# Performance work log

Measured on AMD Instinct MI355X. Metric: run time of the kernel, lower is better.

The kernel has to match this reference:

```python
"""One inference step (DEPTH layers) of a hybrid chunk-causal streaming encoder.

Per layer: h = RMSNorm(x); ONE combined input projection h @ w_in whose columns are split among
  * head group A (Conformer convolution module, 512 channels): GLU -> causal depthwise conv (width 31)
    -> LayerNorm over channels -> swish
  * head group B (differential attention, 4 heads, q/k head dim 64 per map, value dim 128):
    softmax(q1 k1^T + bias) - lambda * softmax(q2 k2^T + bias) over the block-causal chunk mask,
    T5 relative-position bias (32 buckets, table shared by all layers), per-head RMSNorm * (1 - lambda_init)
  outputs concatenated over groups -> ONE output projection -> residual add;
then h2 = RMSNorm(x); PEER product-key single-neuron expert retrieval (16384 experts, 8 heads, top-16)
-> residual add. A final RMSNorm closes the trunk.

Inputs:
  x_prompt   (BATCH, SEQ, D_MODEL)            first SEQ frames of BATCH new streams (positions 0..SEQ-1)
  x_sample   (DEC_BATCH, DEC_SEQ, D_MODEL)    next frames of DEC_BATCH running streams (positions PAST_LEN..)
  cache_k    (DEPTH, DEC_BATCH, PAST_LEN, N_HEADS, 2, HEAD_DIM)  cached k1/k2 rows
  cache_v    (DEPTH, DEC_BATCH, PAST_LEN, N_HEADS, V_DIM)        cached value rows
  state_conv (DEPTH, DEC_BATCH, CONV_WIDTH-1, C_CONV)            last GLU outputs feeding the depthwise conv
  + weights.
Returns the tuple
  (y_prompt  (BATCH, SEQ, D_MODEL),
   y_sample  (DEC_BATCH, DEC_SEQ, D_MODEL),
   k_prompt  (DEPTH, BATCH, SEQ, N_HEADS, 2, HEAD_DIM),
   v_prompt  (DEPTH, BATCH, SEQ, N_HEADS, V_DIM),
   conv_prompt (DEPTH, BATCH, CONV_WIDTH-1, C_CONV),
   k_sample  (DEPTH, DEC_BATCH, DEC_SEQ, N_HEADS, 2, HEAD_DIM),
   v_sample  (DEPTH, DEC_BATCH, DEC_SEQ, N_HEADS, V_DIM),
   conv_sample (DEPTH, DEC_BATCH, CONV_WIDTH-1, C_CONV)).
"""
import math
import jax, jax.numpy as jnp
from jax import lax

D_MODEL = 1024
BATCH = 16
SEQ = 2048
DEPTH = 1
DEC_BATCH = 8
DEC_SEQ = 64
PAST_LEN = 2048

CHUNK = 64
D_MIX = D_MODEL
C_CONV = D_MIX // 2
CONV_WIDTH = 31
N_HEADS = 4
HEAD_DIM = (D_MIX - C_CONV) // (2 * N_HEADS)
V_DIM = 2 * HEAD_DIM
QK_WIDTH = N_HEADS * 2 * HEAD_DIM
ATTN_WIDTH = N_HEADS * V_DIM
D_IN = 2 * C_CONV + 2 * QK_WIDTH + ATTN_WIDTH
N_BUCKETS = 32
MAX_DISTANCE = 128
Q_BLOCK = 128
N_KEYS = 128
N_EXPERTS = N_KEYS * N_KEYS
R_HEADS = 8
TOPK = 16
D_QUERY = 256
D_HALF = D_QUERY // 2
PEER_BLOCK = 128
EPS = 1e-6
NEG = -1e30


def _lambda_init(layer):
    return 0.8 - 0.6 * math.exp(-0.3 * layer)


def _rmsnorm(x, g):
    xf = x.astype(jnp.float32)
    y = xf * lax.rsqrt(jnp.mean(xf * xf, axis=-1, keepdims=True) + EPS)
    return (y * g.astype(jnp.float32)).astype(x.dtype)


def _rel_bucket(rel):
    nb = N_BUCKETS // 2
    max_exact = nb // 2
    ret = jnp.where(rel > 0, nb, 0)
    n = jnp.abs(rel)
    nf = jnp.maximum(n, 1).astype(jnp.float32)
    large = max_exact + (jnp.log(nf / max_exact) / math.log(MAX_DISTANCE / max_exact)
                         * (nb - max_exact)).astype(jnp.int32)
    large = jnp.minimum(large, nb - 1)
    return ret + jnp.where(n < max_exact, n, large)


def _project(x, g_mix, w_in):
    B, S, _ = x.shape
    z = _rmsnorm(x, g_mix) @ w_in
    glu_in, q, k, v = jnp.split(z, [2 * C_CONV, 2 * C_CONV + QK_WIDTH, 2 * C_CONV + 2 * QK_WIDTH], axis=-1)
    a = glu_in[..., :C_CONV] * jax.nn.sigmoid(glu_in[..., C_CONV:])
    q = q.reshape(B, S, N_HEADS, 2, HEAD_DIM)
    k = k.reshape(B, S, N_HEADS, 2, HEAD_DIM)
    v = v.reshape(B, S, N_HEADS, V_DIM)
    return a, q, k, v


def _conv_branch(a, left, conv_w, conv_b, ln_g, ln_b):
    padded = jnp.concatenate([left, a], axis=1)
    y = lax.conv_general_dilated(padded, conv_w[:, None, :], window_strides=(1,), padding='VALID',
                                 dimension_numbers=('NWC', 'WIO', 'NWC'), feature_group_count=C_CONV)
    yf = (y + conv_b).astype(jnp.float32)
    mu = jnp.mean(yf, axis=-1, keepdims=True)
    var = jnp.mean((yf - mu) ** 2, axis=-1, keepdims=True)
    yn = (yf - mu) * lax.rsqrt(var + EPS) * ln_g.astype(jnp.float32) + ln_b.astype(jnp.float32)
    return jax.nn.silu(yn).astype(a.dtype), padded[:, -(CONV_WIDTH - 1):]


def _diff_attn(q, k, v, q_pos, k_pos, rel_bias, lam):
    logits = jnp.einsum('bqhmd,bkhmd->bhmqk', q, k).astype(jnp.float32) * (HEAD_DIM ** -0.5)
    bias = jnp.moveaxis(rel_bias[_rel_bucket(k_pos[None, :] - q_pos[:, None])].astype(jnp.float32), -1, 0)
    logits = logits + bias[None, :, None]
    mask = (k_pos[None, :] // CHUNK) <= (q_pos[:, None] // CHUNK)
    p = jax.nn.softmax(jnp.where(mask, logits, NEG), axis=-1)
    attn = p[:, :, 0] - lam * p[:, :, 1]
    return jnp.einsum('bhqk,bkhe->bqhe', attn.astype(v.dtype), v)


def _subln(o, g, lambda_init):
    of = o.astype(jnp.float32)
    y = of * lax.rsqrt(jnp.mean(of * of, axis=-1, keepdims=True) + EPS) * g.astype(jnp.float32)
    y = y * (1.0 - lambda_init)
    B, S = o.shape[:2]
    return y.reshape(B, S, ATTN_WIDTH).astype(o.dtype)


def _peer(h, w_query, sub_keys, peer_u, peer_v):
    B, S, D = h.shape
    T = B * S
    n_blk = -(-T // PEER_BLOCK)
    flat = jnp.pad(h.reshape(T, D), ((0, n_blk * PEER_BLOCK - T), (0, 0))).reshape(n_blk, PEER_BLOCK, D)

    def one_block(xb):
        q = (xb @ w_query).reshape(PEER_BLOCK, R_HEADS, 2, D_HALF)
        s = jnp.einsum('trpd,rpnd->trpn', q, sub_keys).astype(jnp.float32)
        s_top, i_top = lax.top_k(s, TOPK)
        cand = s_top[:, :, 0, :, None] + s_top[:, :, 1, None, :]
        cand_idx = i_top[:, :, 0, :, None] * N_KEYS + i_top[:, :, 1, None, :]
        best, pos = lax.top_k(cand.reshape(PEER_BLOCK, R_HEADS, TOPK * TOPK), TOPK)
        idx = jnp.take_along_axis(cand_idx.reshape(PEER_BLOCK, R_HEADS, TOPK * TOPK), pos, axis=-1)
        gate = jax.nn.softmax(best, axis=-1)
        act = jax.nn.gelu(jnp.einsum('trkd,td->trk', peer_u[idx], xb).astype(jnp.float32), approximate=False)
        coef = (gate * act).astype(xb.dtype)
        return jnp.einsum('trk,trkd->td', coef, peer_v[idx])

    out = lax.map(one_block, flat)
    return out.reshape(n_blk * PEER_BLOCK, D)[:T].reshape(B, S, D)


def setup_inputs(seed: int = 0) -> dict:
    key = jax.random.key(seed)
    ks = jax.random.split(key, 24)
    nrm = lambda k, shape, s: jax.random.normal(k, shape, jnp.float32) * s
    return {
        "x_prompt": nrm(ks[0], (BATCH, SEQ, D_MODEL), 1.0),
        "x_sample": nrm(ks[1], (DEC_BATCH, DEC_SEQ, D_MODEL), 1.0),
        "cache_k": nrm(ks[2], (DEPTH, DEC_BATCH, PAST_LEN, N_HEADS, 2, HEAD_DIM), 1.0),
        "cache_v": nrm(ks[3], (DEPTH, DEC_BATCH, PAST_LEN, N_HEADS, V_DIM), 1.0),
        "state_conv": nrm(ks[4], (DEPTH, DEC_BATCH, CONV_WIDTH - 1, C_CONV), 0.5),
        "g_mix": 1.0 + nrm(ks[5], (DEPTH, D_MODEL), 0.02),
        "w_in": nrm(ks[6], (DEPTH, D_MODEL, D_IN), D_MODEL ** -0.5),
        "conv_w": nrm(ks[7], (DEPTH, CONV_WIDTH, C_CONV), CONV_WIDTH ** -0.5),
        "conv_b": nrm(ks[8], (DEPTH, C_CONV), 0.02),
        "conv_ln_g": 1.0 + nrm(ks[9], (DEPTH, C_CONV), 0.02),
        "conv_ln_b": nrm(ks[10], (DEPTH, C_CONV), 0.02),
        "lambda_q1": nrm(ks[11], (DEPTH, HEAD_DIM), 0.1),
        "lambda_k1": nrm(ks[12], (DEPTH, HEAD_DIM), 0.1),
        "lambda_q2": nrm(ks[13], (DEPTH, HEAD_DIM), 0.1),
        "lambda_k2": nrm(ks[14], (DEPTH, HEAD_DIM), 0.1),
        "subln_g": 1.0 + nrm(ks[15], (DEPTH, V_DIM), 0.02),
        "rel_bias": nrm(ks[16], (N_BUCKETS, N_HEADS), 0.5),
        "w_out": nrm(ks[17], (DEPTH, D_MIX, D_MODEL), D_MIX ** -0.5),
        "g_ffn": 1.0 + nrm(ks[18], (DEPTH, D_MODEL), 0.02),
        "w_query": nrm(ks[19], (DEPTH, D_MODEL, R_HEADS * D_QUERY), D_MODEL ** -0.5),
        "sub_keys": nrm(ks[20], (DEPTH, R_HEADS, 2, N_KEYS, D_HALF), D_HALF ** -0.5),
        "peer_u": nrm(ks[21], (DEPTH, N_EXPERTS, D_MODEL), D_MODEL ** -0.5),
        "peer_v": nrm(ks[22], (DEPTH, N_EXPERTS, D_MODEL), 0.25),
        "g_final": 1.0 + nrm(ks[23], (D_MODEL,), 0.02),
    }


def reference(x_prompt, x_sample, cache_k, cache_v, state_conv, g_mix, w_in, conv_w, conv_b,
              conv_ln_g, conv_ln_b, lambda_q1, lambda_k1, lambda_q2, lambda_k2, subln_g, rel_bias,
              w_out, g_ffn, w_query, sub_keys, peer_u, peer_v, g_final):
    B, S, _ = x_prompt.shape
    Bd, Sd, _ = x_sample.shape
    past = cache_k.shape[2]
    pos_p = jnp.arange(S, dtype=jnp.int32)
    pos_s = past + jnp.arange(Sd, dtype=jnp.int32)
    pos_all = jnp.arange(past + Sd, dtype=jnp.int32)

    xp, xs = x_prompt, x_sample
    kp_l, vp_l, cp_l, ks_l, vs_l, cs_l = [], [], [], [], [], []
    for l in range(DEPTH):
        lam_init = _lambda_init(l)
        lam = (jnp.exp(jnp.sum(lambda_q1[l].astype(jnp.float32) * lambda_k1[l].astype(jnp.float32)))
               - jnp.exp(jnp.sum(lambda_q2[l].astype(jnp.float32) * lambda_k2[l].astype(jnp.float32)))
               + lam_init)

        a_p, q_p, k_p, v_p = _project(xp, g_mix[l], w_in[l])
        zero_left = jnp.zeros((B, CONV_WIDTH - 1, C_CONV), a_p.dtype)
        conv_p, tail_p = _conv_branch(a_p, zero_left, conv_w[l], conv_b[l], conv_ln_g[l], conv_ln_b[l])
        outs = []
        for start in range(0, S, Q_BLOCK):
            stop = start + Q_BLOCK
            outs.append(_diff_attn(q_p[:, start:stop], k_p[:, :stop], v_p[:, :stop],
                                   pos_p[start:stop], pos_p[:stop], rel_bias, lam))
        att_p = _subln(jnp.concatenate(outs, axis=1), subln_g[l], lam_init)
        xp = xp + jnp.concatenate([conv_p, att_p], axis=-1) @ w_out[l]
        xp = xp + _peer(_rmsnorm(xp, g_ffn[l]), w_query[l], sub_keys[l], peer_u[l], peer_v[l])

        a_s, q_s, k_s, v_s = _project(xs, g_mix[l], w_in[l])
        conv_s, tail_s = _conv_branch(a_s, state_conv[l], conv_w[l], conv_b[l], conv_ln_g[l], conv_ln_b[l])
        keys = jnp.concatenate([cache_k[l], k_s], axis=1)
        vals = jnp.concatenate([cache_v[l], v_s], axis=1)
        att_s = _subln(_diff_attn(q_s, keys, vals, pos_s, pos_all, rel_bias, lam), subln_g[l], lam_init)
        xs = xs + jnp.concatenate([conv_s, att_s], axis=-1) @ w_out[l]
        xs = xs + _peer(_rmsnorm(xs, g_ffn[l]), w_query[l], sub_keys[l], peer_u[l], peer_v[l])

        kp_l.append(k_p); vp_l.append(v_p); cp_l.append(tail_p)
        ks_l.append(k_s); vs_l.append(v_s); cs_l.append(tail_s)

    y_prompt = _rmsnorm(xp, g_final)
    y_sample = _rmsnorm(xs, g_final)
    return (y_prompt, y_sample, jnp.stack(kp_l), jnp.stack(vp_l), jnp.stack(cp_l),
            jnp.stack(ks_l), jnp.stack(vs_l), jnp.stack(cs_l))
```

## Files before the change

kernel.hip:

```cpp
#include <hip/hip_runtime.h>
#include <hip/hip_cooperative_groups.h>
#include <cstdio>
#include <cstdint>
#include <cmath>
namespace cg = cooperative_groups;
#define CE_(a, b) do { const float t_ = fmaxf(a, b); b = fminf(a, b); a = t_; } while (0)
#define SORT16_DESC(V, O) do { CE_(V[(O)+0], V[(O)+1]); CE_(V[(O)+2], V[(O)+3]); CE_(V[(O)+0], V[(O)+2]); CE_(V[(O)+1], V[(O)+3]); CE_(V[(O)+1], V[(O)+2]); CE_(V[(O)+4], V[(O)+5]); CE_(V[(O)+6], V[(O)+7]); CE_(V[(O)+4], V[(O)+6]); CE_(V[(O)+5], V[(O)+7]); CE_(V[(O)+5], V[(O)+6]); CE_(V[(O)+0], V[(O)+4]); CE_(V[(O)+2], V[(O)+6]); CE_(V[(O)+2], V[(O)+4]); CE_(V[(O)+1], V[(O)+5]); CE_(V[(O)+3], V[(O)+7]); CE_(V[(O)+3], V[(O)+5]); CE_(V[(O)+1], V[(O)+2]); CE_(V[(O)+3], V[(O)+4]); CE_(V[(O)+5], V[(O)+6]); CE_(V[(O)+8], V[(O)+9]); CE_(V[(O)+10], V[(O)+11]); CE_(V[(O)+8], V[(O)+10]); CE_(V[(O)+9], V[(O)+11]); CE_(V[(O)+9], V[(O)+10]); CE_(V[(O)+12], V[(O)+13]); CE_(V[(O)+14], V[(O)+15]); CE_(V[(O)+12], V[(O)+14]); CE_(V[(O)+13], V[(O)+15]); CE_(V[(O)+13], V[(O)+14]); CE_(V[(O)+8], V[(O)+12]); CE_(V[(O)+10], V[(O)+14]); CE_(V[(O)+10], V[(O)+12]); CE_(V[(O)+9], V[(O)+13]); CE_(V[(O)+11], V[(O)+15]); CE_(V[(O)+11], V[(O)+13]); CE_(V[(O)+9], V[(O)+10]); CE_(V[(O)+11], V[(O)+12]); CE_(V[(O)+13], V[(O)+14]); CE_(V[(O)+0], V[(O)+8]); CE_(V[(O)+4], V[(O)+12]); CE_(V[(O)+4], V[(O)+8]); CE_(V[(O)+2], V[(O)+10]); CE_(V[(O)+6], V[(O)+14]); CE_(V[(O)+6], V[(O)+10]); CE_(V[(O)+2], V[(O)+4]); CE_(V[(O)+6], V[(O)+8]); CE_(V[(O)+10], V[(O)+12]); CE_(V[(O)+1], V[(O)+9]); CE_(V[(O)+5], V[(O)+13]); CE_(V[(O)+5], V[(O)+9]); CE_(V[(O)+3], V[(O)+11]); CE_(V[(O)+7], V[(O)+15]); CE_(V[(O)+7], V[(O)+11]); CE_(V[(O)+3], V[(O)+5]); CE_(V[(O)+7], V[(O)+9]); CE_(V[(O)+11], V[(O)+13]); CE_(V[(O)+1], V[(O)+2]); CE_(V[(O)+3], V[(O)+4]); CE_(V[(O)+5], V[(O)+6]); CE_(V[(O)+7], V[(O)+8]); CE_(V[(O)+9], V[(O)+10]); CE_(V[(O)+11], V[(O)+12]); CE_(V[(O)+13], V[(O)+14]); } while (0)
#define BITONIC16_DESC(V, O) do { CE_(V[(O)+0], V[(O)+8]); CE_(V[(O)+1], V[(O)+9]); CE_(V[(O)+2], V[(O)+10]); CE_(V[(O)+3], V[(O)+11]); CE_(V[(O)+4], V[(O)+12]); CE_(V[(O)+5], V[(O)+13]); CE_(V[(O)+6], V[(O)+14]); CE_(V[(O)+7], V[(O)+15]); CE_(V[(O)+0], V[(O)+4]); CE_(V[(O)+1], V[(O)+5]); CE_(V[(O)+2], V[(O)+6]); CE_(V[(O)+3], V[(O)+7]); CE_(V[(O)+8], V[(O)+12]); CE_(V[(O)+9], V[(O)+13]); CE_(V[(O)+10], V[(O)+14]); CE_(V[(O)+11], V[(O)+15]); CE_(V[(O)+0], V[(O)+2]); CE_(V[(O)+1], V[(O)+3]); CE_(V[(O)+4], V[(O)+6]); CE_(V[(O)+5], V[(O)+7]); CE_(V[(O)+8], V[(O)+10]); CE_(V[(O)+9], V[(O)+11]); CE_(V[(O)+12], V[(O)+14]); CE_(V[(O)+13], V[(O)+15]); CE_(V[(O)+0], V[(O)+1]); CE_(V[(O)+2], V[(O)+3]); CE_(V[(O)+4], V[(O)+5]); CE_(V[(O)+6], V[(O)+7]); CE_(V[(O)+8], V[(O)+9]); CE_(V[(O)+10], V[(O)+11]); CE_(V[(O)+12], V[(O)+13]); CE_(V[(O)+14], V[(O)+15]); } while (0)
namespace pg8 {
#define PG8_LAS __attribute__((address_space(3)))
typedef unsigned short bf16_t;
typedef short bf16x8 __attribute__((ext_vector_type(8)));
typedef float f32x4 __attribute__((ext_vector_type(4)));
typedef unsigned u32x4 __attribute__((ext_vector_type(4)));
constexpr int BM = 256, BK = 64, HALF = 128, HTB = HALF * BK * 2  , STAGE_BYTES = 8 * HTB, NXCD = 8, WGM = 8;

__host__ __device__ __forceinline__ int lds_byte(int r, int c) { const int st = (r >> 4) * 2 + (c >> 5), rr = r & 15, cc = c & 31, ob = rr * 64 + cc * 2; return st * 1024 + (ob ^ (((ob >> 9) & 1) << 5)); }
__host__ __device__ __forceinline__ void stage_rc(int b, int& R, int& C) { const int st = b / 1024, sb = b % 1024, swz = sb ^ (((sb >> 9) & 1) << 5); R = (st >> 1) * 16 + swz / 64; C = (st & 1) * 32 + (swz % 64) / 2; }
__host__ __device__ __forceinline__ int perm32(int rho) { const int n = rho >> 4, i = rho & 15; return 8 * (i >> 2) + 4 * n + (i & 3); }

struct Unit { int pm, pn; };
struct Gemm { const bf16_t* A; const bf16_t* Bt; int M, N, K; };

struct StaticOrder {
// ... 182 lines not shown
constexpr int DIN = 2560;
constexpr int SKV = 2112;
constexpr float EPS = 1e-6f;
constexpr float LOG2E = 1.4426950408889634f;
constexpr float QSCALE = 0.125f * LOG2E;

constexpr long OUT_Y = 0;
constexpr long OUT_KP = 34078720L, OUT_VP = 50855936L, OUT_CONVP = 67633152L, OUT_KS = 67878912L, OUT_VS = 68141056L, OUT_CONVS = 68403200L, OUT_TOTAL = 68526080L;

constexpr size_t MiB = 1u << 20;
constexpr size_t WS_CTL = 0, CTL_BYTES = 1 * MiB;
constexpr size_t WS_WINT = 1 * MiB;
constexpr size_t WS_WOUTT = 6 * MiB;
constexpr size_t WS_WQT = 8 * MiB;
constexpr size_t WS_SK = 12 * MiB;
constexpr size_t WS_PU8 = 16 * MiB;
constexpr size_t WS_PV8 = 32 * MiB;
constexpr size_t WS_SCU = 48 * MiB;
constexpr size_t WS_SCV = 49 * MiB;
constexpr size_t WS_KS = 80 * MiB;
constexpr size_t WS_VS = 97 * MiB;
constexpr size_t WS_H = 114 * MiB;
constexpr size_t WS_A = 179 * MiB;
constexpr size_t WS_Q = 212 * MiB;
constexpr size_t WS_QP = 114 * MiB;
constexpr size_t WS_KP = 245 * MiB;
constexpr size_t WS_VP = 277 * MiB;
constexpr size_t WS_MIX = 309 * MiB;
constexpr size_t WS_H2 = 309 * MiB;
constexpr size_t WS_TK = 375 * MiB;
constexpr size_t WS_IDX = 408 * MiB;
constexpr size_t WS_GATE = 425 * MiB;
constexpr size_t WS_PACT = 114 * MiB;
constexpr size_t WS_COEF = 375 * MiB;
constexpr size_t WS_XG = 442 * MiB;
constexpr size_t WS_SSQ = 507 * MiB;
constexpr size_t WS_RSTD = 510 * MiB;
constexpr size_t WS_END = 511 * MiB;
static_assert(WS_H + (size_t)NT * 1024 * 2 <= WS_A && WS_A + (size_t)NT * 512 * 2 <= WS_Q && WS_Q + (size_t)NT * 512 * 2 <= WS_KP, "R1");
static_assert(WS_QP + (size_t)NT * 2048 * 2 <= WS_KP && WS_KP + (size_t)NP * 512 * 2 <= WS_VP && WS_VP + (size_t)NP * 512 * 2 <= WS_MIX, "ws map");
static_assert(WS_MIX + (size_t)NT * 1024 * 2 <= WS_TK && WS_TK + (size_t)NT * 256 * 4 <= WS_IDX && WS_IDX + (size_t)NT * 128 * 4 <= WS_GATE && WS_GATE + (size_t)NT * 128 * 4 <= WS_END, "ws map 2");
static_assert(WS_KS + (size_t)8 * SKV * 512 * 2 <= WS_VS && WS_VS + (size_t)8 * SKV * 512 * 2 <= WS_H, "ws map 3");

constexpr int RING_BYTES = 131072;
constexpr int BIAS_OFF = RING_BYTES;
constexpr int MISC_OFF = RING_BYTES + 5120;
constexpr int LDS_BYTES = MISC_OFF + 1024;

struct Params {
    const float* in[24];
    float* out;
    unsigned char* ws;
};

__device__ __forceinline__ unsigned cvtpk(float lo, float hi) { return pg8::cvt_pk_bf16(lo, hi); }
__device__ __forceinline__ float bflo(unsigned w) { return __uint_as_float(w << 16); }
__device__ __forceinline__ float bfhi(unsigned w) { return __uint_as_float(w & 0xffff0000u); }
__device__ __forceinline__ float wave_sum(float v) {
#pragma unroll
    for (int o = 1; o < 64; o <<= 1) v += __shfl_xor(v, o);
    return v;
}
typedef float f32x2 __attribute__((ext_vector_type(2)));
#define DPP_ADD(v, ctrl) v += __builtin_bit_cast(float, __builtin_amdgcn_update_dpp(0, __builtin_bit_cast(int, v), ctrl, 0xf, 0xf, true))
__device__ __forceinline__ float rl_f(float v, int l) { return __uint_as_float(__builtin_amdgcn_readlane(__float_as_uint(v), l)); }
__device__ __forceinline__ float wave_total(float v) {
// ... 100 lines not shown
#pragma unroll
                        for (int j = 0; j < 4; ++j) a[n][j] = x[j] / (1.f + __expf(-g[j]));
                    }
                    u32x4 w; w.x = cvt_pk_bf16(a[0][0], a[0][1]); w.y = cvt_pk_bf16(a[0][2], a[0][3]); w.z = cvt_pk_bf16(a[1][0], a[1][1]); w.w = cvt_pk_bf16(a[1][2], a[1][3]);
                    *(u32x4*)(A + (size_t)row * 512 + c) = w;
                    if (toff >= 0) { *(f32x4*)(out + toff + c) = a[0]; *(f32x4*)(out + toff + c + 4) = a[1]; }
                }
        } else {
            const int sec = (pn - 4) >> 1, colbase = ((pn - 4) & 1) * 256;
#pragma unroll
            for (int ai = 0; ai < 2; ++ai)
#pragma unroll
                for (int m = 0; m < 4; ++m) {
                    const int row = row0 + ai * HALF + m * 16;
                    const bool isp = row < NP; const int rr = row - NP;
                    bf16_t* bdst; float* fdst;
                    if (sec == 0) { bdst = Q + (size_t)row * 512; fdst = nullptr; }
                    else if (sec == 1) { bdst = isp ? KP + (size_t)row * 512 : KS + ((size_t)(rr >> 6) * SKV + 2048 + (rr & 63)) * 512; fdst = isp ? out + OUT_KP + (size_t)row * 512 : out + OUT_KS + (size_t)rr * 512; }
                    else { bdst = isp ? VP + (size_t)row * 512 : VS + ((size_t)(rr >> 6) * SKV + 2048 + (rr & 63)) * 512; fdst = isp ? out + OUT_VP + (size_t)row * 512 : out + OUT_VS + (size_t)rr * 512; }
#pragma unroll
                    for (int bj = 0; bj < 2; ++bj) {
                        const int col = colbase + 128 * bj + 32 * wc + 8 * fq;
                        const f32x4 v0 = acc[ai][bj][m][0], v1 = acc[ai][bj][m][1];
                        if (sec == 0) { const f32x4 s0 = v0 * QSCALE, s1 = v1 * QSCALE; u32x4 w; w.x = cvt_pk_bf16(s0[0], s0[1]); w.y = cvt_pk_bf16(s0[2], s0[3]); w.z = cvt_pk_bf16(s1[0], s1[1]); w.w = cvt_pk_bf16(s1[2], s1[3]); *(u32x4*)(bdst + col) = w; }
                        else { u32x4 w; w.x = cvt_pk_bf16(v0[0], v0[1]); w.y = cvt_pk_bf16(v0[2], v0[3]); w.z = cvt_pk_bf16(v1[0], v1[1]); w.w = cvt_pk_bf16(v1[2], v1[3]); *(u32x4*)(bdst + col) = w;
                               __builtin_nontemporal_store(v0, (f32x4*)(fdst + col)); __builtin_nontemporal_store(v1, (f32x4*)(fdst + col + 4)); }
                    }
                }
        }
    }
};
struct EpiRes {
    static constexpr bool PERM = true, AFTER_DRAIN = false;
    const float* xp; const float* xs; float* out; bf16_t* xg; const float* gff; float* ssq;
    __device__ __forceinline__ void operator()(const f32x4 (&acc)[2][2][4][2], const Unit& u, int wr, int wc, int fr, int fq) const {
        const int row0 = u.pm * BM + wr * 64 + fr;
        f32x4 gg[2][2];
#pragma unroll
        for (int bj = 0; bj < 2; ++bj)
#pragma unroll
            for (int n = 0; n < 2; ++n) gg[bj][n] = *(const f32x4*)(gff + u.pn * BM + 128 * bj + 32 * wc + 8 * fq + 4 * n);
#pragma unroll
        for (int ai = 0; ai < 2; ++ai)
#pragma unroll
            for (int m = 0; m < 4; ++m) {
                const int row = row0 + ai * HALF + m * 16;
                const float* xr = row < NP ? xp + (size_t)row * DM : xs + (size_t)(row - NP) * DM;
                float* orow = out + (size_t)row * DM; bf16_t* grow = xg + (size_t)row * DM;
                float sq = 0.f;
#pragma unroll
                for (int bj = 0; bj < 2; ++bj) {
                    const int col = u.pn * BM + 128 * bj + 32 * wc + 8 * fq;
                    const f32x4 v0 = *(const f32x4*)(xr + col) + acc[ai][bj][m][0], v1 = *(const f32x4*)(xr + col + 4) + acc[ai][bj][m][1];
                    *(f32x4*)(orow + col) = v0; *(f32x4*)(orow + col + 4) = v1;
                    const f32x4 h0 = v0 * gg[bj][0], h1 = v1 * gg[bj][1];
                    u32x4 w; w.x = cvt_pk_bf16(h0[0], h0[1]); w.y = cvt_pk_bf16(h0[2], h0[3]); w.z = cvt_pk_bf16(h1[0], h1[1]); w.w = cvt_pk_bf16(h1[2], h1[3]);
                    *(u32x4*)(grow + col) = w;
                    sq += ((v0[0] * v0[0] + v0[1] * v0[1]) + (v0[2] * v0[2] + v0[3] * v0[3])) + ((v1[0] * v1[0] + v1[1] * v1[1]) + (v1[2] * v1[2] + v1[3] * v1[3]));
                }
                sq += __shfl_xor(sq, 16); sq += __shfl_xor(sq, 32);
                if (fq == 0) ssq[(size_t)row * 16 + u.pn * 4 + wc] = sq;
            }
    }
};
}

__device__ __forceinline__ int winrow(int n) { return n < 1024 ? (256 * ((n & 511) >> 7) + 128 * (n >> 9) + (n & 127)) : n; }
template <bool WIN> __device__ __forceinline__ void transpose_item(const float* W, int K, int N, bf16_t* WT, LAS float* scr, int item, int lane) {
    const int nblk = N / 32, kb = item / nblk, nb = item % nblk, k0 = 64 * kb, n0 = 32 * nb;
#pragma unroll 8
    for (int i = 0; i < 32; ++i) { const int kk = 2 * i + (lane >> 5); scr[kk * 33 + (lane & 31)] = W[(size_t)(k0 + kk) * N + n0 + (lane & 31)]; }
    LDS_WAIT();
    const int c = lane & 7;
#pragma unroll
    for (int j = 0; j < 4; ++j) {
        const int n = (lane >> 3) + 8 * j; const LAS float* s = scr + (8 * c) * 33 + n;
        u32x4 o; o.x = cvtpk(s[0 * 33], s[1 * 33]); o.y = cvtpk(s[2 * 33], s[3 * 33]); o.z = cvtpk(s[4 * 33], s[5 * 33]); o.w = cvtpk(s[6 * 33], s[7 * 33]);
        const int dr = WIN ? winrow(n0 + n) : (n0 + n);
        *(u32x4*)(WT + (size_t)dr * K + k0 + 8 * c) = o;
    }
    LDS_WAIT();
}
__device__ __forceinline__ void cvt_stream(const float* src, bf16_t* dst, size_t n8, size_t gt, size_t ngt) {
    for (size_t i = gt; i < n8; i += ngt) {
        const f32x4 a = *(const f32x4*)(src + i * 8), b = *(const f32x4*)(src + i * 8 + 4);
        u32x4 o; o.x = cvtpk(a[0], a[1]); o.y = cvtpk(a[2], a[3]); o.z = cvtpk(b[0], b[1]); o.w = cvtpk(b[2], b[3]);
        *(u32x4*)(dst + i * 8) = o;
// ... 244 lines not shown
    }
    __syncthreads();
    if (active && map == 0) {
        float ss = 0.f;
#pragma unroll
        for (int mt = 0; mt < 4; ++mt)
#pragma unroll
            for (int r = 0; r < 16; ++r) { const float v = o[mt][r] * inv + X[(mt * 16 + r) * 64 + lane]; o[mt][r] = v; ss += v * v; }
        ss += __shfl_xor(ss, 32);
        const float rsn = 0.8f / sqrtf(ss * (1.f / 128.f) + EPS);
        bf16_t* orow = MIX + (size_t)(qrow0 + 32 * rg + r32) * 1024 + 512 + h * 128;
        const float* sg = p.in[15];
#pragma unroll
        for (int mt = 0; mt < 4; ++mt)
#pragma unroll
            for (int g4 = 0; g4 < 4; ++g4) {
                const int e = 32 * mt + 8 * g4 + 4 * hi;
                const f32x4 gg = *(const f32x4*)(sg + e);
                u32x2 w; w.x = cvtpk(o[mt][4 * g4 + 0] * rsn * gg[0], o[mt][4 * g4 + 1] * rsn * gg[1]); w.y = cvtpk(o[mt][4 * g4 + 2] * rsn * gg[2], o[mt][4 * g4 + 3] * rsn * gg[3]);
                *(u32x2*)(orow + e) = w;
            }
    }
    __syncthreads();
}

__device__ __forceinline__ void unpack8(const u32x4 w, float (&f)[8]) { f[0] = bflo(w.x); f[1] = bfhi(w.x); f[2] = bflo(w.y); f[3] = bfhi(w.y); f[4] = bflo(w.z); f[5] = bfhi(w.z); f[6] = bflo(w.w); f[7] = bfhi(w.w); }
__device__ __forceinline__ void conv_unit(const Params& p, LAS unsigned char* lds, int cu, int tid, int lane, int wid) {
    const bf16_t* A = (const bf16_t*)(p.ws + WS_A);
    bf16_t* MIX = (bf16_t*)(p.ws + WS_MIX);
    const float* cb = p.in[8]; const float* lg = p.in[9]; const float* lb = p.in[10]; const float* st = p.in[4];
    const int row0 = cu * 64;
    const bool isp = row0 < NP;
    const int s0 = isp ? (row0 & 2047) : 0, rbase = row0 - s0, bd = isp ? 0 : ((row0 - NP) >> 6);
    __syncthreads();
    for (int c = tid; c < 94 * 64; c += 512) {
        const int rr = c >> 6, ch = c & 63, sp = s0 - 30 + rr;
        u32x4 v = (u32x4){0u, 0u, 0u, 0u};
        if (sp >= 0) v = *(const u32x4*)(A + (size_t)(rbase + sp) * 512 + ch * 8);
        else if (!isp) { const float* sr = st + ((size_t)bd * 30 + (30 + sp)) * 512 + ch * 8; const f32x4 a0 = *(const f32x4*)sr, a1 = *(const f32x4*)(sr + 4);
            v.x = cvtpk(a0[0], a0[1]); v.y = cvtpk(a0[2], a0[3]); v.z = cvtpk(a1[0], a1[1]); v.w = cvtpk(a1[2], a1[3]); }
        *(LAS u32x4*)(lds + L_CA + rr * 1024 + ch * 16) = v;
    }
    __syncthreads();
    {
        const LAS unsigned short* ac = (const LAS unsigned short*)(lds + L_CA) + tid;
        const LAS unsigned short* wc = (const LAS unsigned short*)(lds + L_CW) + tid;
        unsigned P[47];
#pragma unroll
        for (int k = 0; k < 47; ++k) P[k] = (unsigned)ac[(2 * k) * 512] | ((unsigned)ac[(2 * k + 1) * 512] << 16);
        unsigned WE[16], WO[16];
#pragma unroll
        for (int m = 0; m < 16; ++m) {
            const unsigned w0 = wc[(2 * m) * 512], w1 = (2 * m + 1 <= 30) ? (unsigned)wc[(2 * m + 1) * 512] : 0u, wm = (m > 0) ? (unsigned)wc[(2 * m - 1) * 512] : 0u;
            WE[m] = w0 | (w1 << 16);
            WO[m] = wm | (w0 << 16);
        }
        const float bias = cb[tid];
        __syncthreads();
        LAS unsigned short* yc = (LAS unsigned short*)(lds + L_CA) + tid;
#pragma unroll
        for (int u = 0; u < 32; ++u) {
            float ye = bias, yo = bias;
#pragma unroll
            for (int m = 0; m < 16; ++m) {
                const unsigned pp = P[u + m];
                ye += bflo(WE[m]) * bflo(pp) + bfhi(WE[m]) * bfhi(pp);
                yo += bflo(WO[m]) * bflo(pp) + bfhi(WO[m]) * bfhi(pp);
            }
            const unsigned w = cvtpk(ye, yo);
            yc[(2 * u) * 512] = (unsigned short)(w & 0xffffu); yc[(2 * u + 1) * 512] = (unsigned short)(w >> 16);
        }
    }
    __syncthreads();
    {
        const int c0 = lane * 8;
        float g8[8], b8[8];
        { const f32x4 y0 = *(const f32x4*)(lg + c0), y1 = *(const f32x4*)(lg + c0 + 4), z0 = *(const f32x4*)(lb + c0), z1 = *(const f32x4*)(lb + c0 + 4);
#pragma unroll
          for (int q = 0; q < 4; ++q) { g8[q] = y0[q]; g8[4 + q] = y1[q]; b8[q] = z0[q]; b8[4 + q] = z1[q]; } }
#pragma unroll 2
        for (int i = 0; i < 8; ++i) {
            const int t = wid * 8 + i;
            float y[8]; unpack8(*(const LAS u32x4*)(lds + L_CA + t * 1024 + lane * 16), y);
            float sm = 0.f, sq = 0.f;
#pragma unroll
            for (int c = 0; c < 8; ++c) { sm += y[c]; sq += y[c] * y[c]; }
            const float mu = wave_total(sm) * (1.f / 512.f);
            const float var = fmaxf(wave_total(sq) * (1.f / 512.f) - mu * mu, 0.f);
            const float rstd = 1.f / sqrtf(var + EPS);
#pragma unroll
            for (int c = 0; c < 8; ++c) { y[c] = (y[c] - mu) * rstd * g8[c] + b8[c]; y[c] = y[c] / (1.f + __expf(-y[c])); }
            u32x4 w; w.x = cvtpk(y[0], y[1]); w.y = cvtpk(y[2], y[3]); w.z = cvtpk(y[4], y[5]); w.w = cvtpk(y[6], y[7]);
            *(u32x4*)(MIX + (size_t)(row0 + t) * 1024 + c0) = w;
        }
    }
    __syncthreads();
}

constexpr int N_SAMPLE_UNITS = 32, N_PROMPT_UNITS = 1024, N_CONV_UNITS = NT / 64, N_UNITS = N_SAMPLE_UNITS + N_PROMPT_UNITS + N_CONV_UNITS;

__device__ __forceinline__ void phase2(const Params& p, LAS unsigned char* lds, int tid, int lane, int wid, int cidx, int mode) {
    LAS float* bt = (LAS float*)(lds + L_BIAS);
    for (int e = tid; e < 4 * 320; e += 512) { const int hh = e / 320, rel = (e % 320) - 256; bt[e] = (p.in[16][rel_bucket(rel) * 4 + hh] - p.in[16][15 * 4 + hh]) * LOG2E; }
    for (int c = tid; c < 31 * 64; c += 512) {
        const float* wr = p.in[7] + (size_t)c * 8; const f32x4 a0 = *(const f32x4*)wr, a1 = *(const f32x4*)(wr + 4);
        u32x4 v; v.x = cvtpk(a0[0], a0[1]); v.y = cvtpk(a0[2], a0[3]); v.z = cvtpk(a1[0], a1[1]); v.w = cvtpk(a1[2], a1[3]);
        *(LAS u32x4*)(lds + L_CW + c * 16) = v;
    }
    const float d1 = wave_sum(p.in[11][lane] * p.in[12][lane]), d2 = wave_sum(p.in[13][lane] * p.in[14][lane]);
    const float lam = expf(d1) - expf(d2) + 0.2f;
    unsigned* ctr = (unsigned*)(p.ws + WS_CTL) + 64 * cidx;
    volatile LAS unsigned* sw = (volatile LAS unsigned*)(lds + MISC_OFF);
    __syncthreads();
    for (;;) {
        __syncthreads();
        if (tid == 0) sw[0] = atomicAdd(ctr, 1u);
        __syncthreads();
        const int u = (int)sw[0];
        if (u >= N_UNITS) break;
        if (mode == 1 && u >= N_SAMPLE_UNITS + N_PROMPT_UNITS) continue;
        if (mode == 2 && u < N_SAMPLE_UNITS + N_PROMPT_UNITS) continue;
        int tid_ = tid; asm volatile("" : "+v"(tid_));
        if (u < N_SAMPLE_UNITS + N_PROMPT_UNITS) {
            const int v = u - N_SAMPLE_UNITS; const int bh = v & 63; const bool smp = u < N_SAMPLE_UNITS;
            attn_unit(p, lds, smp ? 1 : 0, smp ? (u >> 2) : (bh >> 2), smp ? (u & 3) : (bh & 3), smp ? 0 : 15 - (v >> 6), lam, tid_, tid_ & 63, wid);
        } else conv_unit(p, lds, u - N_SAMPLE_UNITS - N_PROMPT_UNITS, tid_, tid_ & 63, wid);
    }
}
}
// ... 224 lines not shown
    for (size_t i0 = (size_t)blockIdx.x * 512 + tid; i0 < n4; i0 += 2 * stride) {
        f32x4 a[2], g[2]; u32x4 e[2]; f32x4 pa[2][8]; float rs[2];
#pragma unroll
        for (int u = 0; u < 2; ++u) {
            const size_t it = (i0 + u * stride < n4 ? i0 + u * stride : i0) * 4;
#pragma unroll
            for (int xx = 0; xx < 8; ++xx) pa[u][xx] = *(const f32x4*)(PACT + (size_t)xx * n + it);
            e[u] = *(const u32x4*)(IDX + it); g[u] = *(const f32x4*)(GATE + it); rs[u] = RSTD[it >> 7];
        }
        float su[2][4], sv[2][4];
#pragma unroll
        for (int u = 0; u < 2; ++u)
#pragma unroll
            for (int j = 0; j < 4; ++j) { su[u][j] = SCU[e[u][j]]; sv[u][j] = SCV[e[u][j]]; }
#pragma unroll
        for (int u = 0; u < 2; ++u) {
            a[u] = ((pa[u][0] + pa[u][1]) + (pa[u][2] + pa[u][3])) + ((pa[u][4] + pa[u][5]) + (pa[u][6] + pa[u][7]));
            f32x4 c;
#pragma unroll
            for (int j = 0; j < 4; ++j) c[j] = g[u][j] * gelu_erf(a[u][j] * (rs[u] * su[u][j])) * sv[u][j];
            if (i0 + u * stride < n4) *(f32x4*)(COEF + (i0 + u * stride) * 4) = c;
        }
    }
}

constexpr int P5V_LDS_PER_WAVE = 1024 + 8 * 136 * 4;
__device__ __forceinline__ void phase5v(const Params& p, LAS unsigned char* lds, int lane, int wave) {
    int x, gwx, nwx; slice_group(x, gwx, nwx, wave);
    const unsigned char* PV8 = p.ws + WS_PV8 + (size_t)x * 16384 * 128;
    const int* IDX = (const int*)(p.ws + WS_IDX); const float* COEF = (const float*)(p.ws + WS_COEF);
    LAS int* l_idx = (LAS int*)(lds + wave * P5V_LDS_PER_WAVE); LAS float* l_cf = (LAS float*)(l_idx + 128); LAS float* red = l_cf + 128;
    const int g = lane >> 3, sub = lane & 7;
    const unsigned char* rowp = PV8 + sub * 16;
    const int c1 = 16 * (lane & 7) + (lane >> 3);
    int r_idxA = 0, r_idxB = 0; float r_cA = 0.f, r_cB = 0.f;
    u32x4 qA[16], qB[16]; f32x4 cfA[4], cfB[4]; float xA0 = 0.f, xA1 = 0.f, xB0 = 0.f, xB1 = 0.f;
#define P5V_LOADIDX(T) do { if ((T) < NT) { r_idxA = IDX[(size_t)(T) * 128 + lane]; r_idxB = IDX[(size_t)(T) * 128 + 64 + lane]; r_cA = COEF[(size_t)(T) * 128 + lane]; r_cB = COEF[(size_t)(T) * 128 + 64 + lane]; } } while (0)
#define P5V_ISSUE(Q, CF, X0, X1, T) do { if ((T) < NT) { l_idx[lane] = r_idxA; l_idx[64 + lane] = r_idxB; l_cf[lane] = r_cA; l_cf[64 + lane] = r_cB; \
        { const float* xr_ = p.out + (size_t)(T) * DM + 128 * x; X0 = xr_[c1]; X1 = xr_[c1 + 8]; } \
        _Pragma("unroll") for (int q_ = 0; q_ < 4; ++q_) { const u32x4 iv = *(const LAS u32x4*)(l_idx + 16 * g + 4 * q_); CF[q_] = *(const LAS f32x4*)(l_cf + 16 * g + 4 * q_); \
            Q[4 * q_] = *(const u32x4*)(rowp + (size_t)iv.x * 128); Q[4 * q_ + 1] = *(const u32x4*)(rowp + (size_t)iv.y * 128); \
            Q[4 * q_ + 2] = *(const u32x4*)(rowp + (size_t)iv.z * 128); Q[4 * q_ + 3] = *(const u32x4*)(rowp + (size_t)iv.w * 128); } } } while (0)
#define P5V_COMPUTE(Q, CF, X0, X1, T) do { \
        f32x2 acc[8]; \
        _Pragma("unroll") for (int j = 0; j < 8; ++j) acc[j] = (f32x2){0.f, 0.f}; \
        _Pragma("unroll") for (int i = 0; i < 16; ++i) { \
            const float cs_ = CF[i >> 2][i & 3]; const f32x2 c2 = (f32x2){cs_, cs_}; \
            acc[0] = __builtin_elementwise_fma(__builtin_amdgcn_cvt_pk_f32_fp8(Q[i].x, false), c2, acc[0]); \
            acc[1] = __builtin_elementwise_fma(__builtin_amdgcn_cvt_pk_f32_fp8(Q[i].x, true), c2, acc[1]); \
            acc[2] = __builtin_elementwise_fma(__builtin_amdgcn_cvt_pk_f32_fp8(Q[i].y, false), c2, acc[2]); \
            acc[3] = __builtin_elementwise_fma(__builtin_amdgcn_cvt_pk_f32_fp8(Q[i].y, true), c2, acc[3]); \
            acc[4] = __builtin_elementwise_fma(__builtin_amdgcn_cvt_pk_f32_fp8(Q[i].z, false), c2, acc[4]); \
            acc[5] = __builtin_elementwise_fma(__builtin_amdgcn_cvt_pk_f32_fp8(Q[i].z, true), c2, acc[5]); \
            acc[6] = __builtin_elementwise_fma(__builtin_amdgcn_cvt_pk_f32_fp8(Q[i].w, false), c2, acc[6]); \
            acc[7] = __builtin_elementwise_fma(__builtin_amdgcn_cvt_pk_f32_fp8(Q[i].w, true), c2, acc[7]); } \
        _Pragma("unroll") for (int j = 0; j < 8; ++j) { red[g * 136 + (2 * j) * 8 + sub] = acc[j].x; red[g * 136 + (2 * j + 1) * 8 + sub] = acc[j].y; } \
        float s1 = X0, s2_ = X1; \
        _Pragma("unroll") for (int gg = 0; gg < 8; ++gg) { s1 += red[gg * 136 + lane]; s2_ += red[gg * 136 + 64 + lane]; } \
        { float* xr_ = p.out + (size_t)(T) * DM + 128 * x; xr_[c1] = s1; xr_[c1 + 8] = s2_; } } while (0)
    int tok = gwx;
    P5V_LOADIDX(tok);
    P5V_ISSUE(qA, cfA, xA0, xA1, tok);
    P5V_LOADIDX(tok + nwx);
    for (; tok < NT; tok += 2 * nwx) {
        P5V_ISSUE(qB, cfB, xB0, xB1, tok + nwx);
        P5V_LOADIDX(tok + 2 * nwx);
        P5V_COMPUTE(qA, cfA, xA0, xA1, tok);
        if (tok + nwx >= NT) break;
        P5V_ISSUE(qA, cfA, xA0, xA1, tok + 2 * nwx);
        P5V_LOADIDX(tok + 3 * nwx);
        P5V_COMPUTE(qB, cfB, xB0, xB1, tok + nwx);
    }
#undef P5V_LOADIDX
#undef P5V_ISSUE
#undef P5V_COMPUTE
}

__device__ __forceinline__ void phase6(const Params& p, int lane, int wave) {
    const int gw = blockIdx.x * 8 + wave, NGW = gridDim.x * 8;
    const f32x4* gr = (const f32x4*)p.in[23] + lane;
    for (int m = gw; m < NT; m += 2 * NGW) {
        const bool two = m + NGW < NT;
        f32x4* xa = (f32x4*)(p.out + (size_t)m * DM) + lane; f32x4* xb = (f32x4*)(p.out + (size_t)(two ? m + NGW : m) * DM) + lane;
        f32x4 va[4], vb[4]; float sa = 0.f, sb = 0.f;
#pragma unroll
        for (int j = 0; j < 4; ++j) { va[j] = xa[64 * j]; vb[j] = xb[64 * j]; }
#pragma unroll
        for (int j = 0; j < 4; ++j) { sa += (va[j][0] * va[j][0] + va[j][1] * va[j][1]) + (va[j][2] * va[j][2] + va[j][3] * va[j][3]); sb += (vb[j][0] * vb[j][0] + vb[j][1] * vb[j][1]) + (vb[j][2] * vb[j][2] + vb[j][3] * vb[j][3]); }
        const float ra_ = 1.f / sqrtf(wave_total(sa) * (1.f / DM) + EPS), rb_ = 1.f / sqrtf(wave_total(sb) * (1.f / DM) + EPS);
#pragma unroll
        for (int j = 0; j < 4; ++j) { const f32x4 gg = gr[64 * j]; __builtin_nontemporal_store(va[j] * ra_ * gg, xa + 64 * j); if (two) __builtin_nontemporal_store(vb[j] * rb_ * gg, xb + 64 * j); }
    }
}

__global__ void __launch_bounds__(512, 2) fwd_megakernel(Params p) {
    extern __shared__ __attribute__((aligned(16))) unsigned char lds_raw[];
    LAS unsigned char* lds = (LAS unsigned char*)lds_raw;
    const int tid0 = threadIdx.x, wave = __builtin_amdgcn_readfirstlane(tid0 >> 6);
#define PHASE_IDS() int tid = tid0; asm volatile("" : "+v"(tid)); const int lane = tid & 63; (void)lane
    const int G = gridDim.x;
    volatile LAS unsigned* MISC = (volatile LAS unsigned*)(lds + MISC_OFF);
    if (tid0 < 32) MISC[tid0] = 0u;
    __syncthreads();
    XcdBarrier bar = xcd_barrier_post((unsigned*)(p.ws + WS_CTL) + 4096, MISC + 8);
#define GSYNC() xcd_barrier(bar)

#ifndef RPT_MASK
#define RPT_MASK 0
#endif
#if RPT_MASK
#define RPT(bit) for (int rpt_ = 0; rpt_ < (((RPT_MASK) >> (bit)) & 1) + 1; ++rpt_)
#else
#define RPT(bit) if (constexpr int rpt_ = 0; true)
#endif
    RPT(0) { PHASE_IDS(); phase0(p, lds, tid, lane, wave); GSYNC(); }
    RPT(1) {
        PHASE_IDS();
        pg8::Gemm g{(const bf16_t*)(p.ws + WS_H), (const bf16_t*)(p.ws + WS_WINT), NT, DIN, 1024};
        pg8::StaticOrder S; S.init(NT, DIN, G, (int)blockIdx.x);
        pg8::EpiProj E{(bf16_t*)(p.ws + WS_A), (bf16_t*)(p.ws + WS_Q), (bf16_t*)(p.ws + WS_KP), (bf16_t*)(p.ws + WS_VP), (bf16_t*)(p.ws + WS_KS), (bf16_t*)(p.ws + WS_VS), p.out};
        pg8::gemm_phase<pg8::EpiProj, pg8::StaticOrder, true, true>(lds, g, S, E);
        {
            const int nwg = (NT / 256) * (DIN / 256), rem = nwg % G, c = (int)blockIdx.x;
            if (rem == 0) prep_late(p, lds, tid, lane, wave, c, G);
            else if (c >= rem) prep_late(p, lds, tid, lane, wave, c - rem, G - rem);
        }
        GSYNC();
    }
    #ifndef P2MODE
#define P2MODE 0
#endif
    RPT(2) { PHASE_IDS(); att::phase2(p, lds, tid, lane, wave, rpt_, (((RPT_MASK) >> 2) & 1) && rpt_ == 0 ? P2MODE : 0); GSYNC(); }
    RPT(3) {
        PHASE_IDS();
        pg8::Gemm g{(const bf16_t*)(p.ws + WS_MIX), (const bf16_t*)(p.ws + WS_WOUTT), NP, 1024, 1024};
        pg8::StaticOrder S; S.init(NP, 1024, G, (int)blockIdx.x);
        pg8::EpiRes E{p.in[0], p.in[1], p.out, (bf16_t*)(p.ws + WS_XG), p.in[18], (float*)(p.ws + WS_SSQ)};
        pg8::gemm_phase<pg8::EpiRes, pg8::StaticOrder, true, true>(lds, g, S, E);
        {
            const float* xs = p.in[1]; float* xo = p.out + (size_t)NP * DM; bf16_t* go = (bf16_t*)(p.ws + WS_XG) + (size_t)NP * DM; const float* gff = p.in[18]; float* sso = (float*)(p.ws + WS_SSQ) + (size_t)NP * 16;
            mini_gemm((const bf16_t*)(p.ws + WS_MIX) + (size_t)NP * DM, (const bf16_t*)(p.ws + WS_WOUTT), 1024, lane, wave,
                      [=](int row, int cb, int fq, const pg8::f32x4 (&a)[4]) {
                          float sq = 0.f;
#pragma unroll
                          for (int n = 0; n < 4; ++n) {
                              const int col = cb * 64 + 16 * n + 4 * fq;
                              const pg8::f32x4 v = *(const pg8::f32x4*)(xs + (size_t)row * DM + col) + a[n];
                              *(pg8::f32x4*)(xo + (size_t)row * DM + col) = v;
                              *(u32x2*)(go + (size_t)row * DM + col) = pg8::pack4(v * *(const pg8::f32x4*)(gff + col));
                              sq += (v[0] * v[0] + v[1] * v[1]) + (v[2] * v[2] + v[3] * v[3]);
                          }
                          sq += __shfl_xor(sq, 16); sq += __shfl_xor(sq, 32);
                          if (fq == 0) sso[(size_t)row * 16 + cb] = sq;
                      });
        }
        GSYNC();
    }
    RPT(5) {
        PHASE_IDS();
        pg8::Gemm g{(const bf16_t*)(p.ws + WS_XG), (const bf16_t*)(p.ws + WS_WQT), NP, 2048, 1024};
        pg8::StaticOrder S; S.init(NP, 2048, G, (int)blockIdx.x);
        pg8::EpiBf16<0> E{(bf16_t*)(p.ws + WS_QP), 2048, nullptr, 0, 0, 1.f};
        pg8::gemm_phase<pg8::EpiBf16<0>, pg8::StaticOrder, true, true>(lds, g, S, E);
        {
            bf16_t* qo = (bf16_t*)(p.ws + WS_QP) + (size_t)NP * 2048;
            mini_gemm((const bf16_t*)(p.ws + WS_XG) + (size_t)NP * DM, (const bf16_t*)(p.ws + WS_WQT), 2048, lane, wave,
                      [=](int row, int cb, int fq, const pg8::f32x4 (&a)[4]) {
#pragma unroll
                          for (int n = 0; n < 4; ++n) *(u32x2*)(qo + (size_t)row * 2048 + cb * 64 + 16 * n + 4 * fq) = pg8::pack4(a[n]);
                      });
        }
        GSYNC();
    }
    RPT(6) { PHASE_IDS(); phase4b(p, lds, tid, lane, wave); GSYNC(); }
    RPT(7) { PHASE_IDS(); phase5a(p, lds, tid); GSYNC(); }
    RPT(8) { PHASE_IDS(); phase5u(p, lds, lane, wave); GSYNC(); }
    RPT(9) { PHASE_IDS(); phase5c(p, tid); GSYNC(); }
    { PHASE_IDS(); phase5v(p, lds, lane, wave); }
    GSYNC();
    { PHASE_IDS(); phase6(p, lane, wave); }
}
// ... 24 lines not shown
```

Baseline: 1.617 ms.

## Keep post-attention residual in bf16 workspace instead of fp32 output buffer

```diff
diff --git a/kernel.hip b/kernel.hip
--- a/kernel.hip
+++ b/kernel.hip
@@ -238,6 +238,7 @@
 constexpr size_t WS_IDX = 408 * MiB;
 constexpr size_t WS_GATE = 425 * MiB;
 constexpr size_t WS_PACT = 114 * MiB;
+constexpr size_t WS_X3 = 114 * MiB;
 constexpr size_t WS_COEF = 375 * MiB;
 constexpr size_t WS_XG = 442 * MiB;
 constexpr size_t WS_SSQ = 507 * MiB;
@@ -404,7 +405,7 @@
 };
 struct EpiRes {
     static constexpr bool PERM = true, AFTER_DRAIN = false;
-    const float* xp; const float* xs; float* out; bf16_t* xg; const float* gff; float* ssq;
+    const float* xp; const float* xs; bf16_t* xg; const float* gff; float* ssq;
     __device__ __forceinline__ void operator()(const f32x4 (&acc)[2][2][4][2], const Unit& u, int wr, int wc, int fr, int fq) const {
         const int row0 = u.pm * BM + wr * 64 + fr;
         f32x4 gg[2][2];
@@ -418,13 +419,12 @@
             for (int m = 0; m < 4; ++m) {
                 const int row = row0 + ai * HALF + m * 16;
                 const float* xr = row < NP ? xp + (size_t)row * DM : xs + (size_t)(row - NP) * DM;
-                float* orow = out + (size_t)row * DM; bf16_t* grow = xg + (size_t)row * DM;
+                bf16_t* grow = xg + (size_t)row * DM;
                 float sq = 0.f;
 #pragma unroll
                 for (int bj = 0; bj < 2; ++bj) {
                     const int col = u.pn * BM + 128 * bj + 32 * wc + 8 * fq;
                     const f32x4 v0 = *(const f32x4*)(xr + col) + acc[ai][bj][m][0], v1 = *(const f32x4*)(xr + col + 4) + acc[ai][bj][m][1];
-                    *(f32x4*)(orow + col) = v0; *(f32x4*)(orow + col + 4) = v1;
                     const f32x4 h0 = v0 * gg[bj][0], h1 = v1 * gg[bj][1];
                     u32x4 w; w.x = cvt_pk_bf16(h0[0], h0[1]); w.y = cvt_pk_bf16(h0[2], h0[3]); w.z = cvt_pk_bf16(h1[0], h1[1]); w.w = cvt_pk_bf16(h1[2], h1[3]);
                     *(u32x4*)(grow + col) = w;
@@ -735,7 +735,6 @@
     const int row0 = cu * 64;
     const bool isp = row0 < NP;
     const int s0 = isp ? (row0 & 2047) : 0, rbase = row0 - s0, bd = isp ? 0 : ((row0 - NP) >> 6);
-    __syncthreads();
     for (int c = tid; c < 94 * 64; c += 512) {
         const int rr = c >> 6, ch = c & 63, sp = s0 - 30 + rr;
         u32x4 v = (u32x4){0u, 0u, 0u, 0u};
@@ -797,7 +796,6 @@
             *(u32x4*)(MIX + (size_t)(row0 + t) * 1024 + c0) = w;
         }
     }
-    __syncthreads();
 }
 
 constexpr int N_SAMPLE_UNITS = 32, N_PROMPT_UNITS = 1024, N_CONV_UNITS = NT / 64, N_UNITS = N_SAMPLE_UNITS + N_PROMPT_UNITS + N_CONV_UNITS;
@@ -1088,12 +1086,14 @@
     LAS int* l_idx = (LAS int*)(lds + wave * P5V_LDS_PER_WAVE); LAS float* l_cf = (LAS float*)(l_idx + 128); LAS float* red = l_cf + 128;
     const int g = lane >> 3, sub = lane & 7;
     const unsigned char* rowp = PV8 + sub * 16;
-    const int c1 = 16 * (lane & 7) + (lane >> 3);
+    const int c1 = 2 * lane;
+    const bf16_t* XG = (const bf16_t*)(p.ws + WS_XG) + 128 * x + c1; bf16_t* X3 = (bf16_t*)(p.ws + WS_X3) + 128 * x + c1;
+    const float ig0 = 1.f / p.in[18][128 * x + c1], ig1 = 1.f / p.in[18][128 * x + c1 + 1];
     int r_idxA = 0, r_idxB = 0; float r_cA = 0.f, r_cB = 0.f;
-    u32x4 qA[16], qB[16]; f32x4 cfA[4], cfB[4]; float xA0 = 0.f, xA1 = 0.f, xB0 = 0.f, xB1 = 0.f;
+    u32x4 qA[16], qB[16]; f32x4 cfA[4], cfB[4]; unsigned xA0 = 0u, xA1 = 0u, xB0 = 0u, xB1 = 0u;
 #define P5V_LOADIDX(T) do { if ((T) < NT) { r_idxA = IDX[(size_t)(T) * 128 + lane]; r_idxB = IDX[(size_t)(T) * 128 + 64 + lane]; r_cA = COEF[(size_t)(T) * 128 + lane]; r_cB = COEF[(size_t)(T) * 128 + 64 + lane]; } } while (0)
 #define P5V_ISSUE(Q, CF, X0, X1, T) do { if ((T) < NT) { l_idx[lane] = r_idxA; l_idx[64 + lane] = r_idxB; l_cf[lane] = r_cA; l_cf[64 + lane] = r_cB; \
-        { const float* xr_ = p.out + (size_t)(T) * DM + 128 * x; X0 = xr_[c1]; X1 = xr_[c1 + 8]; } \
+        X0 = *(const unsigned*)(XG + (size_t)(T) * DM); (void)X1; \
         _Pragma("unroll") for (int q_ = 0; q_ < 4; ++q_) { const u32x4 iv = *(const LAS u32x4*)(l_idx + 16 * g + 4 * q_); CF[q_] = *(const LAS f32x4*)(l_cf + 16 * g + 4 * q_); \
             Q[4 * q_] = *(const u32x4*)(rowp + (size_t)iv.x * 128); Q[4 * q_ + 1] = *(const u32x4*)(rowp + (size_t)iv.y * 128); \
             Q[4 * q_ + 2] = *(const u32x4*)(rowp + (size_t)iv.z * 128); Q[4 * q_ + 3] = *(const u32x4*)(rowp + (size_t)iv.w * 128); } } } while (0)
@@ -1110,10 +1110,10 @@
             acc[5] = __builtin_elementwise_fma(__builtin_amdgcn_cvt_pk_f32_fp8(Q[i].z, true), c2, acc[5]); \
             acc[6] = __builtin_elementwise_fma(__builtin_amdgcn_cvt_pk_f32_fp8(Q[i].w, false), c2, acc[6]); \
             acc[7] = __builtin_elementwise_fma(__builtin_amdgcn_cvt_pk_f32_fp8(Q[i].w, true), c2, acc[7]); } \
-        _Pragma("unroll") for (int j = 0; j < 8; ++j) { red[g * 136 + (2 * j) * 8 + sub] = acc[j].x; red[g * 136 + (2 * j + 1) * 8 + sub] = acc[j].y; } \
-        float s1 = X0, s2_ = X1; \
-        _Pragma("unroll") for (int gg = 0; gg < 8; ++gg) { s1 += red[gg * 136 + lane]; s2_ += red[gg * 136 + 64 + lane]; } \
-        { float* xr_ = p.out + (size_t)(T) * DM + 128 * x; xr_[c1] = s1; xr_[c1 + 8] = s2_; } } while (0)
+        _Pragma("unroll") for (int j = 0; j < 8; ++j) *(LAS f32x2*)(red + g * 136 + 16 * sub + 2 * j) = acc[j]; \
+        f32x2 s12 = (f32x2){bflo(X0) * ig0, bfhi(X0) * ig1}; \
+        _Pragma("unroll") for (int gg = 0; gg < 8; ++gg) s12 += *(const LAS f32x2*)(red + gg * 136 + 2 * lane); \
+        *(unsigned*)(X3 + (size_t)(T) * DM) = cvtpk(s12.x, s12.y); } while (0)
     int tok = gwx;
     P5V_LOADIDX(tok);
     P5V_ISSUE(qA, cfA, xA0, xA1, tok);
@@ -1135,17 +1135,23 @@
 __device__ __forceinline__ void phase6(const Params& p, int lane, int wave) {
     const int gw = blockIdx.x * 8 + wave, NGW = gridDim.x * 8;
     const f32x4* gr = (const f32x4*)p.in[23] + lane;
+    const bf16_t* X3 = (const bf16_t*)(p.ws + WS_X3);
     for (int m = gw; m < NT; m += 2 * NGW) {
-        const bool two = m + NGW < NT;
-        f32x4* xa = (f32x4*)(p.out + (size_t)m * DM) + lane; f32x4* xb = (f32x4*)(p.out + (size_t)(two ? m + NGW : m) * DM) + lane;
+        const bool two = m + NGW < NT; const int m2 = two ? m + NGW : m;
+        const u32x2* xa = (const u32x2*)(X3 + (size_t)m * DM) + lane; const u32x2* xb = (const u32x2*)(X3 + (size_t)m2 * DM) + lane;
+        u32x2 wa[4], wb[4];
+#pragma unroll
+        for (int j = 0; j < 4; ++j) { wa[j] = xa[64 * j]; wb[j] = xb[64 * j]; }
         f32x4 va[4], vb[4]; float sa = 0.f, sb = 0.f;
 #pragma unroll
-        for (int j = 0; j < 4; ++j) { va[j] = xa[64 * j]; vb[j] = xb[64 * j]; }
-#pragma unroll
-        for (int j = 0; j < 4; ++j) { sa += (va[j][0] * va[j][0] + va[j][1] * va[j][1]) + (va[j][2] * va[j][2] + va[j][3] * va[j][3]); sb += (vb[j][0] * vb[j][0] + vb[j][1] * vb[j][1]) + (vb[j][2] * vb[j][2] + vb[j][3] * vb[j][3]); }
+        for (int j = 0; j < 4; ++j) {
+            va[j] = (f32x4){bflo(wa[j].x), bfhi(wa[j].x), bflo(wa[j].y), bfhi(wa[j].y)}; vb[j] = (f32x4){bflo(wb[j].x), bfhi(wb[j].x), bflo(wb[j].y), bfhi(wb[j].y)};
+            sa += (va[j][0] * va[j][0] + va[j][1] * va[j][1]) + (va[j][2] * va[j][2] + va[j][3] * va[j][3]); sb += (vb[j][0] * vb[j][0] + vb[j][1] * vb[j][1]) + (vb[j][2] * vb[j][2] + vb[j][3] * vb[j][3]);
+        }
         const float ra_ = 1.f / sqrtf(wave_total(sa) * (1.f / DM) + EPS), rb_ = 1.f / sqrtf(wave_total(sb) * (1.f / DM) + EPS);
-#pragma unroll
-        for (int j = 0; j < 4; ++j) { const f32x4 gg = gr[64 * j]; __builtin_nontemporal_store(va[j] * ra_ * gg, xa + 64 * j); if (two) __builtin_nontemporal_store(vb[j] * rb_ * gg, xb + 64 * j); }
+        f32x4* ya = (f32x4*)(p.out + (size_t)m * DM) + lane; f32x4* yb = (f32x4*)(p.out + (size_t)m2 * DM) + lane;
+#pragma unroll
+        for (int j = 0; j < 4; ++j) { const f32x4 gg = gr[64 * j]; __builtin_nontemporal_store(va[j] * ra_ * gg, ya + 64 * j); if (two) __builtin_nontemporal_store(vb[j] * rb_ * gg, yb + 64 * j); }
     }
 }
 
@@ -1191,10 +1197,10 @@
         PHASE_IDS();
         pg8::Gemm g{(const bf16_t*)(p.ws + WS_MIX), (const bf16_t*)(p.ws + WS_WOUTT), NP, 1024, 1024};
         pg8::StaticOrder S; S.init(NP, 1024, G, (int)blockIdx.x);
-        pg8::EpiRes E{p.in[0], p.in[1], p.out, (bf16_t*)(p.ws + WS_XG), p.in[18], (float*)(p.ws + WS_SSQ)};
+        pg8::EpiRes E{p.in[0], p.in[1], (bf16_t*)(p.ws + WS_XG), p.in[18], (float*)(p.ws + WS_SSQ)};
         pg8::gemm_phase<pg8::EpiRes, pg8::StaticOrder, true, true>(lds, g, S, E);
         {
-            const float* xs = p.in[1]; float* xo = p.out + (size_t)NP * DM; bf16_t* go = (bf16_t*)(p.ws + WS_XG) + (size_t)NP * DM; const float* gff = p.in[18]; float* sso = (float*)(p.ws + WS_SSQ) + (size_t)NP * 16;
+            const float* xs = p.in[1]; bf16_t* go = (bf16_t*)(p.ws + WS_XG) + (size_t)NP * DM; const float* gff = p.in[18]; float* sso = (float*)(p.ws + WS_SSQ) + (size_t)NP * 16;
             mini_gemm((const bf16_t*)(p.ws + WS_MIX) + (size_t)NP * DM, (const bf16_t*)(p.ws + WS_WOUTT), 1024, lane, wave,
                       [=](int row, int cb, int fq, const pg8::f32x4 (&a)[4]) {
                           float sq = 0.f;
@@ -1202,7 +1208,6 @@
                           for (int n = 0; n < 4; ++n) {
                               const int col = cb * 64 + 16 * n + 4 * fq;
                               const pg8::f32x4 v = *(const pg8::f32x4*)(xs + (size_t)row * DM + col) + a[n];
-                              *(pg8::f32x4*)(xo + (size_t)row * DM + col) = v;
                               *(u32x2*)(go + (size_t)row * DM + col) = pg8::pack4(v * *(const pg8::f32x4*)(gff + col));
                               sq += (v[0] * v[0] + v[1] * v[1]) + (v[2] * v[2] + v[3] * v[3]);
                           }
```

Measured after the change: 1.533 ms. -5.2%, faster.
